# Optimization experiments

Hardware: AMD Instinct MI355X
Metric: run time of the kernel (lower is better)

## Reference

```python
import jax, jax.numpy as jnp
from jax import lax

D_MODEL = 2048
BATCH = 8
SEQ = 4096
DEPTH = 4
DEC_BATCH = 4
DEC_SEQ = 2048

GRID_W = 64
ATT_WIDTH = D_MODEL // 2
RWKV_WIDTH = D_MODEL - ATT_WIDTH
ATT_HEAD_DIM = 128
ATT_HEADS = ATT_WIDTH // ATT_HEAD_DIM
RWKV_HEAD_DIM = 64
RWKV_HEADS = RWKV_WIDTH // RWKV_HEAD_DIM
NA_ROWS = 8
NA_COLS = 16
DECAY_LORA = 64
AAA_LORA = 64
MV_LORA = 32
GATE_LORA = 64
D_FF = 4 * D_MODEL
IN_WIDTH = 3 * ATT_WIDTH + 3 * RWKV_WIDTH
NORM_EPS = 1e-6
GN_EPS = 64e-5


def rmsnorm(x, g):
    xf = x.astype(jnp.float32)
    y = xf * lax.rsqrt(jnp.mean(xf * xf, axis=-1, keepdims=True) + NORM_EPS)
    return (y * g.astype(jnp.float32)).astype(x.dtype)


def token_shift(u, mu):
    prev = jnp.pad(u[:, :-1], ((0, 0), (1, 0), (0, 0)))
    nxt = jnp.pad(u[:, 1:], ((0, 0), (0, 1), (0, 0)))
    return u + mu[0] * (prev - u) + mu[1] * (nxt - u)


def neighbourhood_attention(q, k, v, rpb):
    B, T, H, Dh = q.shape
    rows = T // GRID_W
    wr = min(NA_ROWS, rows)
    qg = q.reshape(B, rows, GRID_W, H, Dh)
    kg = k.reshape(B, rows, GRID_W, H, Dh)
    vg = v.reshape(B, rows, GRID_W, H, Dh)
    cols = jnp.arange(GRID_W)
    col_start = jnp.clip(cols - NA_COLS // 2, 0, GRID_W - NA_COLS)
    col_idx = col_start[:, None] + jnp.arange(NA_COLS)[None, :]
    dc = col_idx - cols[:, None]
    scale = ATT_HEAD_DIM ** -0.5

    def row_block(r):
        rs = jnp.clip(r - wr // 2, 0, rows - wr)
        q_r = lax.dynamic_index_in_dim(qg, r, axis=1, keepdims=False)
        k_w = lax.dynamic_slice_in_dim(kg, rs, wr, axis=1)
        v_w = lax.dynamic_slice_in_dim(vg, rs, wr, axis=1)
        k_sel = k_w[:, :, col_idx]
        v_sel = v_w[:, :, col_idx]
        dr = rs + jnp.arange(wr) - r
        bias = rpb[:, (dr + NA_ROWS - 1)[None, :, None], (dc + NA_COLS - 1)[:, None, :]]
        s = jnp.einsum('bqhd,bwqchd->bhqwc', q_r, k_sel).astype(jnp.float32) * scale
        s = s + bias.astype(jnp.float32)[None]
        p = jax.nn.softmax(s.reshape(B, H, GRID_W, wr * NA_COLS), axis=-1)
        p = p.reshape(B, H, GRID_W, wr, NA_COLS).astype(v.dtype)
        return jnp.einsum('bhqwc,bwqchd->bqhd', p, v_sel)

    out = lax.map(row_block, jnp.arange(rows))
    return jnp.moveaxis(out, 0, 1).reshape(B, T, H, Dh)


def wkv_scan(r, w, k, v, a, b, reverse):
    f32 = jnp.float32
    B, T, H, N = r.shape
    xs = tuple(jnp.moveaxis(u.astype(f32), 1, 0) for u in (r, w, k, v, a, b))

    def step(S, inp):
        r_t, w_t, k_t, v_t, a_t, b_t = inp
        sa = jnp.einsum('bhij,bhj->bhi', S, a_t)
        S = S * w_t[:, :, None, :] + sa[..., None] * b_t[:, :, None, :] + v_t[..., None] * k_t[:, :, None, :]
        return S, jnp.einsum('bhij,bhj->bhi', S, r_t)

    S0 = jnp.zeros((B, H, N, N), f32)
    _, y = lax.scan(step, S0, xs, reverse=reverse)
    return jnp.moveaxis(y, 0, 1)


def heads(u):
    return u.reshape(u.shape[:-1] + (RWKV_HEADS, RWKV_HEAD_DIM))


def rwkv_time_mix(h, r, k, v, v_first, mu_rkv, mu_x, w0, w1, w2, a0, a1, a2, g1, g2,
                  k_k, k_a, r_k, ln_w, ln_b, vres):
    f32 = jnp.float32
    B, T, _ = h.shape
    r = token_shift(r, mu_rkv[0])
    k = token_shift(k, mu_rkv[1])
    v = token_shift(v, mu_rkv[2])
    xw = token_shift(h, mu_x[0])
    xa = token_shift(h, mu_x[1])
    xg = token_shift(h, mu_x[2])
    if vres is None:
        v_first = v
    else:
        mu_v, v0, v1, v2 = vres
        xv = token_shift(h, mu_v)
        v = v + (v_first - v) * jax.nn.sigmoid(v0 + (xv @ v1) @ v2)
    w_log = w0[:, None, None, :] + jnp.einsum('ebtr,erc->ebtc', jnp.tanh(jnp.einsum('btd,edr->ebtr', xw, w1)), w2)
    decay = jnp.exp(-jnp.exp(-jax.nn.softplus(-w_log.astype(f32)) - 0.5))
    a = jax.nn.sigmoid(a0[:, None, None, :] + jnp.einsum('ebtr,erc->ebtc', jnp.einsum('btd,edr->ebtr', xa, a1), a2))
    g = jax.nn.sigmoid(xg @ g1) @ g2
    kk = heads((k * k_k).astype(f32))
    kk = kk * lax.rsqrt(jnp.maximum(jnp.sum(kk * kk, axis=-1, keepdims=True), 1e-24))
    k_dir = k[None] * (1.0 + (a - 1.0) * k_a)
    rh = heads(r)
    vh = heads(v)
    y = jnp.zeros((B, T, RWKV_HEADS, RWKV_HEAD_DIM), f32)
    for d, reverse in ((0, False), (1, True)):
        kd = heads(k_dir[d])
        ad = heads(a[d]).astype(f32)
        y = y + wkv_scan(rh, heads(decay[d]), kd, vh, -kk, kk * ad, reverse)
        y = y + (jnp.sum(rh * kd * r_k, axis=-1, keepdims=True) * vh).astype(f32)
    mean = jnp.mean(y, axis=-1, keepdims=True)
    var = jnp.mean(jnp.square(y - mean), axis=-1, keepdims=True)
    y = ((y - mean) * lax.rsqrt(var + GN_EPS)).reshape(B, T, RWKV_WIDTH)
    y = (y * ln_w.astype(f32) + ln_b.astype(f32)).astype(h.dtype)
    return y * g, v_first


def trunk(x, c, w_ada, b_ada, g_pre_mix, g_post_mix, g_pre_ffn, g_post_ffn, w_in, rpb,
          g_att_out, mu_rkv, mu_x, w0, w1, w2, a0, a1, a2, g1, g2, mu_v, v0, v1, v2,
          k_k, k_a, r_k, ln_x_w, ln_x_b, w_out, w_ffn1, w_ffn2):
    B, T, _ = x.shape
    A, R = ATT_WIDTH, RWKV_WIDTH
    cs = jax.nn.silu(c)
    v_first = None
    for l in range(DEPTH):
        mod = (cs @ w_ada[l] + b_ada[l])[:, None, :]
        sh1, sc1, gt1, sh2, sc2, gt2 = jnp.split(mod, 6, axis=-1)
        h = rmsnorm(x, g_pre_mix[l]) * (1.0 + sc1) + sh1
        proj = h @ w_in[l]
        qa, ka, va, rr, kr, vr = jnp.split(proj, [A, 2 * A, 3 * A, 3 * A + R, 3 * A + 2 * R], axis=-1)
        att = neighbourhood_attention(qa.reshape(B, T, ATT_HEADS, ATT_HEAD_DIM),
                                      ka.reshape(B, T, ATT_HEADS, ATT_HEAD_DIM),
                                      va.reshape(B, T, ATT_HEADS, ATT_HEAD_DIM), rpb[l])
        att = rmsnorm(att.reshape(B, T, A), g_att_out[l])
        vres = None if l == 0 else (mu_v[l - 1], v0[l - 1], v1[l - 1], v2[l - 1])
        rw, v_first = rwkv_time_mix(h, rr, kr, vr, v_first, mu_rkv[l], mu_x[l], w0[l], w1[l], w2[l],
                                    a0[l], a1[l], a2[l], g1[l], g2[l], k_k[l], k_a[l], r_k[l],
                                    ln_x_w[l], ln_x_b[l], vres)
        mix = jnp.concatenate([att, rw], axis=-1) @ w_out[l]
        x = x + gt1 * rmsnorm(mix, g_post_mix[l])
        h2 = rmsnorm(x, g_pre_ffn[l]) * (1.0 + sc2) + sh2
        f = jnp.square(jax.nn.relu(h2 @ w_ffn1[l])) @ w_ffn2[l]
        x = x + gt2 * rmsnorm(f, g_post_ffn[l])
    return x


def setup_inputs(seed: int = 0) -> dict:
    key = jax.random.key(seed)
    ks = jax.random.split(key, 40)
    f32 = jnp.float32
    L, D, A, R = DEPTH, D_MODEL, ATT_WIDTH, RWKV_WIDTH

    def nrm(k, shape, scale):
        return jax.random.normal(k, shape, f32) * scale

    def gain(k, shape):
        return 1.0 + 0.02 * jax.random.normal(k, shape, f32)

    def uni(k, shape, lo, hi):
        return jax.random.uniform(k, shape, f32, minval=lo, maxval=hi)

    return {
        "x_prompt": nrm(ks[0], (BATCH, SEQ, D), 1.0),
        "x_sample": nrm(ks[1], (DEC_BATCH, DEC_SEQ, D), 1.0),
        "c_prompt": nrm(ks[2], (BATCH, D), 1.0),
        "c_sample": nrm(ks[3], (DEC_BATCH, D), 1.0),
        "w_ada": nrm(ks[4], (L, D, 6 * D), 0.5 * D ** -0.5),
        "b_ada": nrm(ks[5], (L, 6 * D), 0.02),
        "g_pre_mix": gain(ks[6], (L, D)),
        "g_post_mix": gain(ks[7], (L, D)),
        "g_pre_ffn": gain(ks[8], (L, D)),
        "g_post_ffn": gain(ks[9], (L, D)),
        "w_in": nrm(ks[10], (L, D, IN_WIDTH), D ** -0.5),
        "rpb": nrm(ks[11], (L, ATT_HEADS, 2 * NA_ROWS - 1, 2 * NA_COLS - 1), 0.5),
        "g_att_out": gain(ks[12], (L, A)),
        "mu_rkv": uni(ks[13], (L, 3, 2, R), 0.0, 0.5),
        "mu_x": uni(ks[14], (L, 3, 2, D), 0.0, 0.5),
        "w0": uni(ks[15], (L, 2, R), -5.0, -1.0),
        "w1": nrm(ks[16], (L, 2, D, DECAY_LORA), D ** -0.5),
        "w2": nrm(ks[17], (L, 2, DECAY_LORA, R), 0.3 * DECAY_LORA ** -0.5),
        "a0": nrm(ks[18], (L, 2, R), 0.5),
        "a1": nrm(ks[19], (L, 2, D, AAA_LORA), D ** -0.5),
        "a2": nrm(ks[20], (L, 2, AAA_LORA, R), 0.3 * AAA_LORA ** -0.5),
        "g1": nrm(ks[21], (L, D, GATE_LORA), D ** -0.5),
        "g2": nrm(ks[22], (L, GATE_LORA, R), GATE_LORA ** -0.5),
        "mu_v": uni(ks[23], (L - 1, 2, D), 0.0, 0.5),
        "v0": nrm(ks[24], (L - 1, R), 0.5),
        "v1": nrm(ks[25], (L - 1, D, MV_LORA), D ** -0.5),
        "v2": nrm(ks[26], (L - 1, MV_LORA, R), 0.3 * MV_LORA ** -0.5),
        "k_k": 0.85 + 0.1 * jax.random.normal(ks[27], (L, R), f32),
        "k_a": 1.0 + 0.05 * jax.random.normal(ks[28], (L, R), f32),
        "r_k": nrm(ks[29], (L, RWKV_HEADS, RWKV_HEAD_DIM), 0.1),
        "ln_x_w": gain(ks[30], (L, R)),
        "ln_x_b": nrm(ks[31], (L, R), 0.02),
        "w_out": nrm(ks[32], (L, A + R, D), (A + R) ** -0.5),
        "w_ffn1": nrm(ks[33], (L, D, D_FF), D ** -0.5),
        "w_ffn2": nrm(ks[34], (L, D_FF, D), D_FF ** -0.5),
    }


def reference(x_prompt, x_sample, c_prompt, c_sample, w_ada, b_ada, g_pre_mix, g_post_mix,
              g_pre_ffn, g_post_ffn, w_in, rpb, g_att_out, mu_rkv, mu_x, w0, w1, w2, a0, a1, a2,
              g1, g2, mu_v, v0, v1, v2, k_k, k_a, r_k, ln_x_w, ln_x_b, w_out, w_ffn1, w_ffn2):
    y_prompt = trunk(x_prompt, c_prompt, w_ada, b_ada, g_pre_mix, g_post_mix, g_pre_ffn, g_post_ffn,
                     w_in, rpb, g_att_out, mu_rkv, mu_x, w0, w1, w2, a0, a1, a2, g1, g2, mu_v, v0, v1, v2,
                     k_k, k_a, r_k, ln_x_w, ln_x_b, w_out, w_ffn1, w_ffn2)
    y_sample = trunk(x_sample, c_sample, w_ada, b_ada, g_pre_mix, g_post_mix, g_pre_ffn, g_post_ffn,
                     w_in, rpb, g_att_out, mu_rkv, mu_x, w0, w1, w2, a0, a1, a2, g1, g2, mu_v, v0, v1, v2,
                     k_k, k_a, r_k, ln_x_w, ln_x_b, w_out, w_ffn1, w_ffn2)
    return (y_prompt, y_sample)
```

## Files before the change

kernel.hip:

```cpp
#include <hip/hip_runtime.h>
#include <cstdio>
#include <cstdint>

#ifndef MK_LAUNCH_PER_PHASE
#define MK_LAUNCH_PER_PHASE 0
#define MK_PROBE_REP -1
#define MK_PREP_PROBE 0
#endif
namespace pg8 {
#define PG8_LAS __attribute__((address_space(3)))
typedef unsigned short bf16_t;
typedef short bf16x8 __attribute__((ext_vector_type(8)));
typedef float f32x4 __attribute__((ext_vector_type(4)));
typedef unsigned u32x4 __attribute__((ext_vector_type(4)));
constexpr int BM = 256, BK = 64, HALF = 128, HTB = HALF * BK * 2  , STAGE_BYTES = 8 * HTB, NXCD = 8, WGM = 4;

__host__ __device__ __forceinline__ int lds_byte(int r, int c) { const int st = (r >> 4) * 2 + (c >> 5), rr = r & 15, cc = c & 31, ob = rr * 64 + cc * 2; return st * 1024 + (ob ^ (((ob >> 9) & 1) << 5)); }
__host__ __device__ __forceinline__ void stage_rc(int b, int& R, int& C) { const int st = b / 1024, sb = b % 1024, swz = sb ^ (((sb >> 9) & 1) << 5); R = (st >> 1) * 16 + swz / 64; C = (st & 1) * 32 + (swz % 64) / 2; }
__host__ __device__ __forceinline__ int perm32(int rho) { const int n = rho >> 4, i = rho & 15; return 8 * (i >> 2) + 4 * n + (i & 3); }

struct Unit { int pm, pn; };
struct Gemm { const bf16_t* A; const bf16_t* Bt; int M, N, K; };

struct StaticOrder {
// ... 688 lines not shown
            bf16* obase = mixin + (size_t)(m0 + 64 * (wave >> 1) + 32 * qh) * D + head * 128;
            u32x4 orow[8];
#pragma unroll
            for (int i = 0; i < 8; ++i) { const int p = i * 64 + lane, row = p >> 4, ch = p & 15; orow[i] = *(const LAS u32x4*)(ost + row * 272 + ch * 16); }
            __builtin_amdgcn_sched_barrier(0);
#pragma unroll
            for (int i = 0; i < 8; ++i) { const int p = i * 64 + lane, row = p >> 4, ch = p & 15; *(u32x4*)(obase + (size_t)row * D + ch * 8) = orow[i]; }
        }
    }
}
#define MFMA16(a, b, c) __builtin_amdgcn_mfma_f32_16x16x32_bf16((a), (b), (c), 0, 0, 0)
constexpr int ACT_LD = 360;
constexpr int PP_OFF = 46080;
enum { PP_MUR0 = 0, PP_MUR1, PP_MUK0, PP_MUK1, PP_MUV0, PP_MUV1, PP_W00, PP_W01, PP_A00, PP_A01, PP_V0, PP_KK, PP_KA, PP_RK };
DI void phase_prep(CArgs& a, LAS unsigned char* lds, int l, int tid, int lane, int wave, int G) {
    const bf16* rcg = (const bf16*)(a.ws + WS_RBUF);
    const bf16* lb = (const bf16*)(a.ws + WS_LORA);
    LAS bf16* act = (LAS bf16*)lds;
    LAS float* prm = (LAS float*)(lds + PP_OFF);
    const bf16* lup = (const bf16*)(a.ws + WS_LUP) + (size_t)l * LUP_LAYER;
    unsigned short* o_r = (unsigned short*)(a.ws + WS_QKV); unsigned short* o_k = o_r + PLANE; unsigned short* o_v = o_k + PLANE;
    unsigned short* o_lw = (unsigned short*)(a.ws + WS_HB);
    unsigned short* o_a = (unsigned short*)(a.ws + WS_EX);
    unsigned short* o_g = (unsigned short*)(a.ws + WS_G);
    unsigned short* vfirst = (unsigned short*)(a.ws + WS_VFIRST);
    float* o_kn = (float*)(a.ws + WS_KN); float* o_bon = o_kn + (size_t)TOK * 16;
    const int fr = lane & 15, fq = lane >> 4;
    __syncthreads();
    {
        float pv[28];
#pragma unroll
        for (int k = 0; k < 28; ++k) { const int v = k >> 1, c = tid + 512 * (k & 1); float x;
            if (v < 6) x = a.in[I_MURKV][(size_t)(l * 3 + (v >> 1)) * 2048 + (v & 1) * 1024 + c];
            else if (v < 8) x = a.in[I_W0][(size_t)l * 2048 + (v - 6) * 1024 + c];
            else if (v < 10) x = a.in[I_A0][(size_t)l * 2048 + (v - 8) * 1024 + c];
            else if (v == 10) x = a.in[I_V0][(size_t)max(l - 1, 0) * 1024 + c];
            else if (v == 11) x = a.in[I_KK][(size_t)l * 1024 + c];
            else if (v == 12) x = a.in[I_KA][(size_t)l * 1024 + c];
            else x = a.in[I_RK][(size_t)l * 1024 + c];
            pv[k] = x; }
        __builtin_amdgcn_sched_barrier(0);
#pragma unroll
        for (int k = 0; k < 28; ++k) { const int v = k >> 1, c = tid + 512 * (k & 1); prm[v * 1024 + c] = (v == 10 && l == 0) ? 0.f : pv[k]; }
    }
    for (int tile = blockIdx.x; tile < TOK / 32; tile += G) {
        const int m0 = tile * 32; int s, t0, T; tokinfo(m0, s, t0, T);
        __syncthreads();
        {
            u32x4 aw[3], awp[3], awn[3];
#pragma unroll
            for (int k = 0; k < 3; ++k) { const int it = min(tid + 512 * k, 32 * 44 - 1), i = it / 44, c = 8 * (it % 44), m = m0 + i, t = t0 + i;
                const bf16* p0 = lb + (size_t)m * NLB + c;
                aw[k] = *(const u32x4*)p0; awp[k] = *(const u32x4*)(p0 + (t > 0 ? -NLB : 0) + LORA); awn[k] = *(const u32x4*)(p0 + (t < T - 1 ? NLB : 0) + 2 * LORA); }
            __builtin_amdgcn_sched_barrier(0);
#pragma unroll
            for (int k = 0; k < 3; ++k) { const int it = tid + 512 * k; if (it < 32 * 44) { const int i = it / 44, c = 8 * (it % 44), t = t0 + i;
                const u32x4 w = aw[k], wp = awp[k], wn = awn[k];
                const float pm = t > 0 ? 1.f : 0.f, nm = t < T - 1 ? 1.f : 0.f;
                float v[8];
#pragma unroll
                for (int j = 0; j < 4; ++j) { v[2 * j] = bflo(w[j]) + pm * bflo(wp[j]) + nm * bflo(wn[j]); v[2 * j + 1] = bfhi(w[j]) + pm * bfhi(wp[j]) + nm * bfhi(wn[j]); }
                if (c < 128) {
#pragma unroll
                    for (int j = 0; j < 8; ++j) v[j] = tanhf_(v[j]); }
                else if (c >= 256 && c < 320) {
#pragma unroll
                    for (int j = 0; j < 8; ++j) v[j] = sigmoidf_(v[j]); }
                u32x4 ow; ow.x = pkbf(v[0], v[1]); ow.y = pkbf(v[2], v[3]); ow.z = pkbf(v[4], v[5]); ow.w = pkbf(v[6], v[7]);
                *(LAS u32x4*)(act + i * ACT_LD + c) = ow; } }
        }
        __syncthreads();
        LAS float* hpart = (LAS float*)(lds + PP_OFF + 57344) + wave * 192;
#pragma unroll 1
        for (int hc = 0; hc < 4; ++hc) {
            const int hp = hc >> 1, cgl = hc & 1, cg = hc;
            const int cbase = 128 * wave + 32 * cg, c0 = cbase + 8 * fq;
            const int wrow0 = cbase + 8 * (fr >> 2) + (fr & 3);
            bf16x8 wf[6][2][2];
#pragma unroll
            for (int mm = 0; mm < 6; ++mm) { const bf16* wt = lup + (mm < 2 ? LUP_W2 + mm * 65536 : mm < 4 ? LUP_A2 + (mm - 2) * 65536 : mm == 4 ? LUP_G2 : LUP_V2); const int kw = (mm == 5) ? 32 : 64;
#pragma unroll
                for (int ks = 0; ks < (mm == 5 ? 1 : 2); ++ks)
#pragma unroll
                    for (int n = 0; n < 2; ++n) wf[mm][ks][n] = *(const bf16x8*)(wt + (size_t)(wrow0 + 4 * n) * kw + 32 * ks + 8 * fq); }
#pragma unroll 1
            for (int tb = 0; tb < 2; ++tb) {
            const int i = 16 * tb + fr, m = m0 + i, t = t0 + i;
            u32x4 cur[10];
            const size_t ob = ((size_t)(4 * wave + cg) * TOK + m) * 32 + 8 * fq;
            {   const bf16* rp_ = rcg + ob; const int tp_ = t > 0 ? -32 : 0, tn_ = t < T - 1 ? 32 : 0;
                cur[0] = *(const u32x4*)rp_; cur[1] = *(const u32x4*)(rp_ + PLANE); cur[2] = *(const u32x4*)(rp_ + 2 * PLANE);
                cur[3] = *(const u32x4*)(rp_ + tp_); cur[4] = *(const u32x4*)(rp_ + tp_ + PLANE); cur[5] = *(const u32x4*)(rp_ + tp_ + 2 * PLANE);
                cur[6] = *(const u32x4*)(rp_ + tn_); cur[7] = *(const u32x4*)(rp_ + tn_ + PLANE); cur[8] = *(const u32x4*)(rp_ + tn_ + 2 * PLANE);
                cur[9] = l > 0 ? __builtin_nontemporal_load((const u32x4*)(vfirst + ob)) : (u32x4){0u, 0u, 0u, 0u}; }
            float pss = 0.f, pb0 = 0.f, pb1 = 0.f;
            const LAS bf16* arow = act + i * ACT_LD + 8 * fq;
#define LUP(name, mm) f32x4 name[2] = {(f32x4){0.f, 0.f, 0.f, 0.f}, (f32x4){0.f, 0.f, 0.f, 0.f}}; { _Pragma("unroll") for (int ks_ = 0; ks_ < ((mm) == 5 ? 1 : 2); ++ks_) { const bf16x8 af_ = *(const LAS bf16x8*)(arow + 64 * (mm) + 32 * ks_); \
                _Pragma("unroll") for (int n_ = 0; n_ < 2; ++n_) name[n_] = MFMA16(wf[mm][ks_][n_], af_, name[n_]); } }
            const LAS float* pp = prm + c0;
#define PRM8(name, vi_) float name[8]; { const f32x4 x0_ = *(const LAS f32x4*)(pp + (vi_) * 1024), x1_ = *(const LAS f32x4*)(pp + (vi_) * 1024 + 4); \
                name[0] = x0_[0]; name[1] = x0_[1]; name[2] = x0_[2]; name[3] = x0_[3]; name[4] = x1_[0]; name[5] = x1_[1]; name[6] = x1_[2]; name[7] = x1_[3]; }
#define BF8(dst, src, msk) float dst[8]; { _Pragma("unroll") for (int j_ = 0; j_ < 4; ++j_) { dst[2 * j_] = (msk) * bflo(src[j_]); dst[2 * j_ + 1] = (msk) * bfhi(src[j_]); } }
#define ST8H(ptr, arr_) do { u32x4 w_; w_[0] = pkh2(arr_[0], arr_[1]); w_[1] = pkh2(arr_[2], arr_[3]); w_[2] = pkh2(arr_[4], arr_[5]); w_[3] = pkh2(arr_[6], arr_[7]); __builtin_nontemporal_store(w_, (u32x4*)(ptr)); } while (0)
            const float pm = t > 0 ? 1.f : 0.f, nm = t < T - 1 ? 1.f : 0.f;
            float rr[8], kk[8];
            {   PRM8(m0_, PP_MUR0) PRM8(m1_, PP_MUR1) BF8(c_, cur[0], 1.f) BF8(p_, cur[3], pm) BF8(n_, cur[6], nm)
#pragma unroll
                for (int j = 0; j < 8; ++j) rr[j] = c_[j] + m0_[j] * (p_[j] - c_[j]) + m1_[j] * (n_[j] - c_[j]);
                ST8H(o_r + ob, rr); }
            {   PRM8(m0_, PP_MUK0) PRM8(m1_, PP_MUK1) BF8(c_, cur[1], 1.f) BF8(p_, cur[4], pm) BF8(n_, cur[7], nm)
#pragma unroll
                for (int j = 0; j < 8; ++j) kk[j] = c_[j] + m0_[j] * (p_[j] - c_[j]) + m1_[j] * (n_[j] - c_[j]);
                ST8H(o_k + ob, kk); }
            {   float vv[8]; PRM8(m0_, PP_MUV0) PRM8(m1_, PP_MUV1) BF8(c_, cur[2], 1.f) BF8(p_, cur[5], pm) BF8(n_, cur[8], nm)
#pragma unroll
                for (int j = 0; j < 8; ++j) vv[j] = c_[j] + m0_[j] * (p_[j] - c_[j]) + m1_[j] * (n_[j] - c_[j]);
                if (l == 0) { ST8H(vfirst + ob, vv); }
                else { PRM8(v0_, PP_V0) LUP(accv, 5)
#pragma unroll
                    for (int j = 0; j < 8; ++j) { const float f = (j & 1) ? hhi(cur[9][j >> 1]) : hlo(cur[9][j >> 1]); const float gte = sigmoidf_(v0_[j] + accv[j >> 2][j & 3]); vv[j] = vv[j] + (f - vv[j]) * gte; } }
                ST8H(o_v + ob, vv); }
            {   PRM8(ka_, PP_KA) PRM8(rk_, PP_RK)
#pragma unroll
                for (int d = 0; d < 2; ++d) { float lw[8], av[8]; PRM8(w0_, PP_W00 + d) PRM8(a0_, PP_A00 + d) LUP(accw, d) LUP(acca, 2 + d)
#pragma unroll
                    for (int j = 0; j < 8; ++j) { lw[j] = -0.6065306597126334f * sigmoidf_(w0_[j] + accw[j >> 2][j & 3]); av[j] = sigmoidf_(a0_[j] + acca[j >> 2][j & 3]);
                        const float pbv = rr[j] * (kk[j] * (1.0f + (av[j] - 1.0f) * ka_[j])) * rk_[j]; if (d == 0) pb0 += pbv; else pb1 += pbv; }
                    ST8H(o_lw + (size_t)d * PLANE + ob, lw); ST8H(o_a + (size_t)d * PLANE + ob, av); } }
            { LUP(accg, 4) u32x4 w; w.x = pkh2(accg[0][0], accg[0][1]); w.y = pkh2(accg[0][2], accg[0][3]); w.z = pkh2(accg[1][0], accg[1][1]); w.w = pkh2(accg[1][2], accg[1][3]);
              __builtin_nontemporal_store(w, (u32x4*)(o_g + ob)); }
            {   PRM8(kkp_, PP_KK)
#pragma unroll
                for (int j = 0; j < 8; ++j) { const float x = kk[j] * kkp_[j]; pss += x * x; } }
#undef PRM8
#undef BF8
#undef ST8H
#undef LUP
            {   float q0 = pss, q1 = pb0, q2 = pb1;
                q0 += __shfl_xor(q0, 16); q0 += __shfl_xor(q0, 32); q1 += __shfl_xor(q1, 16); q1 += __shfl_xor(q1, 32); q2 += __shfl_xor(q2, 16); q2 += __shfl_xor(q2, 32);
                LAS float* hq = hpart + (tb * 16 + fr) * 3;
                if (cgl == 0) { if (lane < 16) { hq[0] = q0; hq[1] = q1; hq[2] = q2; } }
                else if (lane < 16) { q0 += hq[0]; q1 += hq[1]; q2 += hq[2];
                    const size_t o = (size_t)m * 16 + 2 * wave + hp; o_kn[o] = __builtin_amdgcn_rsqf(fmaxf(q0, 1e-24f)); o_bon[o] = q1; o_bon[(size_t)TOK * 16 + o] = q2; } }
            }
        }
    }
}

constexpr int NAT_LD = 144, NAT_ARR = 32 * NAT_LD, CHM_LD = 80, CHM_ARR = 64 * CHM_LD;
constexpr int NAT_ALL = 4 * NAT_ARR, CHM_ALL = 4 * CHM_ARR, NC_BUF = NAT_ALL + CHM_ALL;
constexpr int O_RAW = 0, O_BUF = 20480;
template <int DB> struct SlotMap { static constexpr int O_SM = O_BUF + DB * NC_BUF, O_FLAG = O_SM + DB * 512, BYTES = O_FLAG + 64; };
constexpr int SLOT0 = SlotMap<2>::BYTES, SLOT1 = SlotMap<1>::BYTES;
enum { F_RAW = 0, F_ST0 = 1, F_ST1 = 2, F_CONS = 3 };
DI bf16x8 packc(const f32x16& x, int s) { u32x4 p; p.x = pkbf(x[8 * s + 0], x[8 * s + 1]); p.y = pkbf(x[8 * s + 2], x[8 * s + 3]); p.z = pkbf(x[8 * s + 4], x[8 * s + 5]); p.w = pkbf(x[8 * s + 6], x[8 * s + 7]); return __builtin_bit_cast(bf16x8, p); }
DI void spin_ge(volatile LAS unsigned* f, unsigned v) { unsigned sp = 0; while (*f < v && ++sp < (1u << 24)) __builtin_amdgcn_s_sleep(1); asm volatile("" ::: "memory"); }
DI bf16x8 ld_perm(const LAS unsigned char* row, int s, int h) {
    const s16x4 lo = *(const LAS s16x4*)(row + 2 * (16 * s + 4 * h)), hi = *(const LAS s16x4*)(row + 2 * (16 * s + 8 + 4 * h));
    return __builtin_shufflevector(lo, hi, 0, 1, 2, 3, 4, 5, 6, 7);
}
DI void scan_dma(const unsigned short* const (&src)[5], LAS unsigned char* raw, size_t tokoff, int d, int lane) {
    int tl = lane >> 3, pc = (lane & 7) * 8; asm volatile("" : "+v"(tl), "+v"(pc));
#pragma unroll
    for (int rg = 0; rg < 4; ++rg) { const int R = 8 * rg + tl; const size_t lo = ((size_t)(pc >> 5) * TOK + tokoff + (size_t)(d ? 31 - R : R)) * 32 + (pc & 31);
#pragma unroll
        for (int arr = 0; arr < 5; ++arr)
            __builtin_amdgcn_global_load_lds((const unsigned*)(src[arr] + lo), (LAS unsigned*)(raw + (arr * 32 + rg * 8) * 128), 16, 0, 0); }
}
DI float scan_stage(const LAS unsigned char* raw, LAS unsigned char* nat, LAS unsigned char* chm, const LAS float* kns, int lane, int o0, int o1, float E, float kkc, float kac) {
    const LAS unsigned short* rw = (const LAS unsigned short*)raw + lane;
#pragma unroll 1
    for (int o = o0; o < o1; ++o) {
        const LAS unsigned short* ro = rw + (8 * o) * 64;
        unsigned short xr[8], xk[8], xv[8], xl[8], xa[8];
#pragma unroll
        for (int e8 = 0; e8 < 8; ++e8) { xr[e8] = ro[(0 * 32 + e8) * 64]; xk[e8] = ro[(1 * 32 + e8) * 64]; xv[e8] = ro[(2 * 32 + e8) * 64]; xl[e8] = ro[(3 * 32 + e8) * 64]; xa[e8] = ro[(4 * 32 + e8) * 64]; }
        const f32x4 kn0 = *(const LAS f32x4*)(kns + 8 * o), kn1 = *(const LAS f32x4*)(kns + 8 * o + 4);
        __builtin_amdgcn_sched_barrier(0);
        unsigned pa[4][4];
        float ha[4] = {0.f, 0.f, 0.f, 0.f};
        LAS unsigned short* npo = (LAS unsigned short*)(nat + (8 * o) * NAT_LD) + lane;
#pragma unroll
        for (int e8 = 0; e8 < 8; ++e8) {
            const float r = h2f(xr[e8]), k = h2f(xk[e8]), v = h2f(xv[e8]), lw = h2f(xl[e8]), av = h2f(xa[e8]);
            const float Ep = E; E = E * __expf(lw); const float iE = __builtin_amdgcn_rcpf(E);
            const float kkn = k * kkc * (e8 < 4 ? kn0[e8 & 3] : kn1[e8 & 3]);
            const float kd = k * (1.0f + (av - 1.0f) * kac);
            const float bvec = kkn * av, at = -kkn * Ep, bh = bvec * iE, kh = kd * iE, rt = r * E;
            const unsigned w01 = pkbf(bh, kh), w23 = pkbf(at, rt);
            LAS unsigned short* np_ = npo + e8 * (NAT_LD / 2);
            np_[0] = (unsigned short)w01; np_[NAT_ARR / 2] = (unsigned short)(w01 >> 16); np_[2 * (NAT_ARR / 2)] = (unsigned short)w23; np_[3 * (NAT_ARR / 2)] = (unsigned short)(w23 >> 16);
            if ((e8 & 1) == 0) { ha[0] = at; ha[1] = v; ha[2] = bh; ha[3] = kh; }
            else { pa[0][e8 >> 1] = pkbf(ha[0], at); pa[1][e8 >> 1] = pkbf(ha[1], v); pa[2][e8 >> 1] = pkbf(ha[2], bh); pa[3][e8 >> 1] = pkbf(ha[3], kh); }
        }
#pragma unroll
        for (int ar = 0; ar < 4; ++ar) *(LAS u32x4*)(chm + ar * CHM_ARR + lane * CHM_LD + 16 * o) = (u32x4){pa[ar][0], pa[ar][1], pa[ar][2], pa[ar][3]};
    }
    return E;
}
DI void scan_decode(int unit, int& s, int& hh, int& d) { if (unit < 256) { s = unit >> 5; hh = (unit >> 1) & 15; d = unit & 1; } else { const int uu = unit - 256; s = 8 + (uu >> 5); hh = (uu >> 1) & 15; d = uu & 1; } }
template <int DB> DI void scan_helper(CArgs& a, LAS unsigned char* sm, int l, int unit, int lane, int hsel) {
    int s, hh, d; scan_decode(unit, s, hh, d);
    const int T = seq_len(s), mbase = seq_start(s), ch = hh * 64 + lane, nchunk = T >> 5;
    const unsigned short* i_r = (const unsigned short*)(a.ws + WS_QKV);
    const unsigned short* const src[5] = {i_r, i_r + PLANE, i_r + 2 * PLANE, (const unsigned short*)(a.ws + WS_HB) + (size_t)d * PLANE, (const unsigned short*)(a.ws + WS_EX) + (size_t)d * PLANE};
    const float* g_kn = (const float*)(a.ws + WS_KN) + hh; const float* g_bon = g_kn + (size_t)(1 + d) * TOK * 16;
    const float kkc = a.in[I_KK][l * 1024 + ch], kac = a.in[I_KA][l * 1024 + ch];
    asm volatile("" : "+s"(sm));
    LAS unsigned char* raw = sm + O_RAW;
    volatile LAS unsigned* flg = (volatile LAS unsigned*)(sm + SlotMap<DB>::O_FLAG);
    float knv = 0.f, bnv = 0.f;
    if (hsel == 0) { scan_dma(src, raw, (size_t)2 * hh * TOK + (size_t)(mbase + (d ? T - 32 : 0)), d, lane);
        const size_t o = (size_t)(mbase + (d ? T - 1 - (lane & 31) : (lane & 31))) * 16; knv = g_kn[o]; bnv = g_bon[o];
        asm volatile("s_waitcnt vmcnt(0)" ::: "memory"); }
#pragma unroll 1
    for (int n = 0; n < nchunk; ++n) {
        const int b = (DB == 2) ? (n & 1) : 0;
        LAS unsigned char* nat = sm + O_BUF + b * NC_BUF; LAS unsigned char* chm = nat + NAT_ALL;
        LAS float* ecv = (LAS float*)(sm + SlotMap<DB>::O_SM + b * 512); LAS float* bon = ecv + 64; LAS float* kns = ecv + 96;
        if (hsel == 0) {
            if (n + 1 > DB) spin_ge(flg + F_CONS, (unsigned)(n + 1 - DB));
            { int ln = lane; asm volatile("" : "+v"(ln)); if (ln < 32) { kns[ln] = knv; bon[ln] = bnv; } }
            asm volatile("s_waitcnt lgkmcnt(0)" ::: "memory");
            if (lane == 0) flg[F_RAW] = (unsigned)(n + 1);
            (void)scan_stage(raw, nat, chm, kns, lane, 0, 2, 1.0f, kkc, kac);
            asm volatile("s_waitcnt lgkmcnt(0)" ::: "memory");
            if (lane == 0) flg[F_ST0] = (unsigned)(n + 1);
            spin_ge(flg + F_ST1, (unsigned)(n + 1));
            if (n + 1 < nchunk) { scan_dma(src, raw, (size_t)2 * hh * TOK + (size_t)(mbase + (d ? T - 32 * (n + 2) : 32 * (n + 1))), d, lane);
                const size_t o = (size_t)(mbase + (d ? T - 32 * (n + 1) - 1 - (lane & 31) : 32 * (n + 1) + (lane & 31))) * 16; knv = g_kn[o]; bnv = g_bon[o];
                asm volatile("s_waitcnt vmcnt(0)" ::: "memory"); }
        } else {
            spin_ge(flg + F_RAW, (unsigned)(n + 1));
            const LAS unsigned short* rw = (const LAS unsigned short*)raw + lane;
            float lam = 0.f; unsigned short xl[16];
#pragma unroll
            for (int t = 0; t < 16; ++t) xl[t] = rw[(3 * 32 + t) * 64];
#pragma unroll
            for (int t = 0; t < 16; ++t) lam += h2f(xl[t]);
            const float E = scan_stage(raw, nat, chm, kns, lane, 2, 4, __expf(lam), kkc, kac);
            ecv[lane] = E;
            asm volatile("s_waitcnt lgkmcnt(0)" ::: "memory");
            if (lane == 0) flg[F_ST1] = (unsigned)(n + 1);
        }
    }
}
#define ZERO16(x) do { _Pragma("unroll") for (int _i = 0; _i < 16; ++_i) (x)[_i] = 0.f; } while (0)
template <int DB> DI void scan_unit(CArgs& a, LAS unsigned char* sm, int l, int unit, int lane) {
    int s, hh, d; scan_decode(unit, s, hh, d);
    const int T = seq_len(s), mbase = seq_start(s), nchunk = T >> 5;
    unsigned short* yout = (unsigned short*)(a.ws + WS_RBUF) + (size_t)d * PLANE;
    asm volatile("" : "+s"(sm));
    volatile LAS unsigned* flg = (volatile LAS unsigned*)(sm + SlotMap<DB>::O_FLAG);
    f32x16 ST[2][2];
#pragma unroll
    for (int x = 0; x < 2; ++x)
#pragma unroll
        for (int y = 0; y < 2; ++y) ZERO16(ST[x][y]);
#pragma unroll 1
    for (int c = 0; c < nchunk; ++c) {
        const int tok0 = d ? T - 32 * (c + 1) : 32 * c;
        const int b = (DB == 2) ? (c & 1) : 0;
        const LAS unsigned char* nat = sm + O_BUF + b * NC_BUF; const LAS unsigned char* chm = nat + NAT_ALL;
        const LAS float* ecv = (const LAS float*)(sm + SlotMap<DB>::O_SM + b * 512); const LAS float* bon = ecv + 64;
        spin_ge(flg + F_ST0, (unsigned)(c + 1)); spin_ge(flg + F_ST1, (unsigned)(c + 1));
        int lq = lane; asm volatile("" : "+v"(lq)); const int rq = lq & 31, h = lq >> 5;
        const LAS unsigned char* natr = nat + rq * NAT_LD + 16 * h;
#define NATF(arr, ks) (*(const LAS bf16x8*)(natr + (arr) * NAT_ARR + 32 * (ks)))
#define CHMROW(arr, blk) (chm + (arr) * CHM_ARR + (32 * (blk) + rq) * CHM_LD)
#define CHMF(arr, blk, ks) (*(const LAS bf16x8*)(CHMROW(arr, blk) + 32 * (ks) + 16 * h))
        f32x16 Tm, UakT, Wrb, Wrk;
        ZERO16(UakT); ZERO16(Wrb); ZERO16(Wrk);
        {
            f32x16 Nm, NT, TT;
            ZERO16(Nm); ZERO16(NT);
#pragma unroll
            for (int ks = 0; ks < 4; ++ks) { const bf16x8 fb = NATF(0, ks), fa = NATF(2, ks); Nm = MFMA32(fb, fa, Nm); NT = MFMA32(fa, fb, NT); }
#pragma unroll
            for (int i = 0; i < 16; ++i) { const int row = (i & 3) + 8 * (i >> 2) + 4 * h; Nm[i] = row < rq ? Nm[i] : 0.f; NT[i] = rq < row ? NT[i] : 0.f; Tm[i] = Nm[i] + (row == rq ? 1.f : 0.f); TT[i] = NT[i] + (row == rq ? 1.f : 0.f); }
#pragma unroll
            for (int st = 0; st < 4; ++st) {
                const bf16x8 pN0 = packc(Nm, 0), pN1 = packc(Nm, 1), pT0 = packc(NT, 0), pT1 = packc(NT, 1);
                f32x16 N2; ZERO16(N2); N2 = MFMA32(pT0, pN0, N2); N2 = MFMA32(pT1, pN1, N2);
                f32x16 N2T; ZERO16(N2T);
                if (st < 3) { N2T = MFMA32(pN0, pT0, N2T); N2T = MFMA32(pN1, pT1, N2T); }
                { const bf16x8 fb = NATF(0, st), fk = NATF(1, st), fa = NATF(2, st), fr = NATF(3, st);
                  UakT = MFMA32(fa, fk, UakT); Wrb = MFMA32(fb, fr, Wrb); Wrk = MFMA32(fk, fr, Wrk); }
                const bf16x8 pM0 = packc(N2, 0), pM1 = packc(N2, 1), pU0 = packc(TT, 0), pU1 = packc(TT, 1);
                Tm = MFMA32(pU0, pM0, Tm); Tm = MFMA32(pU1, pM1, Tm);
                if (st < 3) { TT = MFMA32(pM0, pU0, TT); TT = MFMA32(pM1, pU1, TT); Nm = N2; NT = N2T; }
            }
        }
        f32x16 Z[2];
        {   f32x16 X, P[2];
            const float bnc = bon[rq];
#pragma unroll
            for (int i = 0; i < 16; ++i) { const int row = (i & 3) + 8 * (i >> 2) + 4 * h; UakT[i] = rq < row ? UakT[i] : 0.f; Wrb[i] = row <= rq ? Wrb[i] : 0.f; Wrk[i] = row <= rq ? Wrk[i] : 0.f; if (row == rq) Wrk[i] += bnc; }
            const bf16x8 pT0 = packc(Tm, 0), pT1 = packc(Tm, 1);
            ZERO16(X); X = MFMA32(packc(UakT, 0), pT0, X); X = MFMA32(packc(UakT, 1), pT1, X);
            const bf16x8 pX0 = packc(X, 0), pX1 = packc(X, 1);
#pragma unroll
            for (int b2 = 0; b2 < 2; ++b2) { ZERO16(P[b2]); ZERO16(Z[b2]);
                P[b2] = MFMA32(ld_perm(CHMROW(0, b2), 0, h), pT0, P[b2]); P[b2] = MFMA32(ld_perm(CHMROW(0, b2), 1, h), pT1, P[b2]);
                Z[b2] = MFMA32(pX0, ld_perm(CHMROW(1, b2), 0, h), Z[b2]); Z[b2] = MFMA32(pX1, ld_perm(CHMROW(1, b2), 1, h), Z[b2]); }
#pragma unroll
            for (int jb = 0; jb < 2; ++jb) { const bf16x8 p0 = packc(P[jb], 0), p1 = packc(P[jb], 1);
#pragma unroll
                for (int ib = 0; ib < 2; ++ib) { Z[ib] = MFMA32(p0, packc(ST[jb][ib], 0), Z[ib]); Z[ib] = MFMA32(p1, packc(ST[jb][ib], 1), Z[ib]); } }
        }
        {   f32x16 Y[2];
            const bf16x8 pK0 = packc(Wrk, 0), pK1 = packc(Wrk, 1), pW0 = packc(Wrb, 0), pW1 = packc(Wrb, 1);
            const LAS unsigned char* rrow = nat + 3 * NAT_ARR + rq * NAT_LD;
#pragma unroll
            for (int ib = 0; ib < 2; ++ib) { ZERO16(Y[ib]);
                Y[ib] = MFMA32(pK0, ld_perm(CHMROW(1, ib), 0, h), Y[ib]); Y[ib] = MFMA32(pK1, ld_perm(CHMROW(1, ib), 1, h), Y[ib]);
                Y[ib] = MFMA32(pW0, packc(Z[ib], 0), Y[ib]); Y[ib] = MFMA32(pW1, packc(Z[ib], 1), Y[ib]);
#pragma unroll
                for (int jb = 0; jb < 2; ++jb) { Y[ib] = MFMA32(ld_perm(rrow + 64 * jb, 0, h), packc(ST[jb][ib], 0), Y[ib]); Y[ib] = MFMA32(ld_perm(rrow + 64 * jb, 1, h), packc(ST[jb][ib], 1), Y[ib]); } }
#pragma unroll
            for (int ib = 0; ib < 2; ++ib)
#pragma unroll
                for (int i = 0; i < 16; ++i) { const int tau = (i & 3) + 8 * (i >> 2) + 4 * h; const int tok = tok0 + (d ? 31 - tau : tau);
                    yout[(size_t)(mbase + tok) * 1024 + hh * 64 + 32 * ib + rq] = (unsigned short)pkbf(Y[ib][i], 0.f); }
        }
        {
#pragma unroll
            for (int ib = 0; ib < 2; ++ib) { const bf16x8 pZ0 = packc(Z[ib], 0), pZ1 = packc(Z[ib], 1);
#pragma unroll
                for (int jc = 0; jc < 2; ++jc) {
                    ST[jc][ib] = MFMA32(ld_perm(CHMROW(2, jc), 0, h), pZ0, ST[jc][ib]); ST[jc][ib] = MFMA32(ld_perm(CHMROW(2, jc), 1, h), pZ1, ST[jc][ib]);
                    ST[jc][ib] = MFMA32(CHMF(3, jc, 0), CHMF(1, ib, 0), ST[jc][ib]); ST[jc][ib] = MFMA32(CHMF(3, jc, 1), CHMF(1, ib, 1), ST[jc][ib]); } }
#pragma unroll
            for (int jc = 0; jc < 2; ++jc)
#pragma unroll
                for (int g4 = 0; g4 < 4; ++g4) { const f32x4 e = *(const LAS f32x4*)(ecv + 32 * jc + 8 * g4 + 4 * h);
#pragma unroll
                    for (int ib = 0; ib < 2; ++ib) { ST[jc][ib][4 * g4 + 0] *= e.x; ST[jc][ib][4 * g4 + 1] *= e.y; ST[jc][ib][4 * g4 + 2] *= e.z; ST[jc][ib][4 * g4 + 3] *= e.w; } }
        }
#undef NATF
#undef CHMROW
#undef CHMF
        asm volatile("s_waitcnt lgkmcnt(0)" ::: "memory");
        if (lane == 0) flg[F_CONS] = (unsigned)(c + 1);
    }
}
DI void phase_scan(CArgs& a, LAS unsigned char* lds, int l, int lane, int wave, int G) {
    LAS unsigned char* sm1 = lds + SLOT0;
    if (wave == 0 && lane < 16) ((LAS unsigned*)(lds + SlotMap<2>::O_FLAG))[lane] = 0u;
    if (wave == 1 && lane < 16) ((LAS unsigned*)(sm1 + SlotMap<1>::O_FLAG))[lane] = 0u;
    __syncthreads();
    const bool has1 = blockIdx.x < 128;
    const int nbg = G + (G - 128) * 3;
    if (wave == 0) scan_unit<2>(a, lds, l, blockIdx.x, lane);
    else if (wave == 2) scan_helper<2>(a, lds, l, blockIdx.x, lane, 0);
    else if (wave == 3) scan_helper<2>(a, lds, l, blockIdx.x, lane, 1);
    else if (wave == 4) { }
    else if (wave == 5) background_weights(a, l, (LAS float*)(lds + SLOT0 + SLOT1), blockIdx.x, nbg, lane);
    else if (has1) { if (wave == 1) scan_unit<1>(a, sm1, l, 256 + blockIdx.x, lane); else if (wave == 6) scan_helper<1>(a, sm1, l, 256 + blockIdx.x, lane, 0); else scan_helper<1>(a, sm1, l, 256 + blockIdx.x, lane, 1); }
    else { const int q = wave == 1 ? 0 : wave == 6 ? 1 : 2; background_weights(a, l, (LAS float*)(sm1 + q * 4224), G + (blockIdx.x - 128) * 3 + q, nbg, lane); }
}


DI void phase_post(CArgs& a, int l, int lane, int wave, int G) {
    const unsigned short* y0 = (const unsigned short*)(a.ws + WS_RBUF); const unsigned short* y1 = y0 + PLANE;
    unsigned short* mx = (unsigned short*)(a.ws + WS_MIXIN);
    const unsigned short* gbuf = (const unsigned short*)(a.ws + WS_G) + (size_t)(lane >> 3) * TOK * 32 + 4 * (lane & 7);
    const float* ssq = (const float*)(a.ws + WS_SSQ);
    f32x4 lnw[4], lnb[4];
#pragma unroll
    for (int j = 0; j < 4; ++j) { const int c = 4 * (lane + 64 * j); lnw[j] = *(const f32x4*)(a.in[I_LNW] + l * 1024 + c); lnb[j] = *(const f32x4*)(a.in[I_LNB] + l * 1024 + c); }
    u32x2 ny0[4], ny1[4]; f32x4 ns0, ns1; u32x2 ng[4];
#define POST_LOAD(mm_) do { _Pragma("unroll") for (int j = 0; j < 4; ++j) { ny0[j] = __builtin_nontemporal_load((const u32x2*)(y0 + (size_t)(mm_) * 1024) + lane + 64 * j); ny1[j] = __builtin_nontemporal_load((const u32x2*)(y1 + (size_t)(mm_) * 1024) + lane + 64 * j); \
            ng[j] = __builtin_nontemporal_load((const u32x2*)(gbuf + ((size_t)8 * j * TOK + (mm_)) * 32)); } \
            ns0 = *(const f32x4*)(ssq + (size_t)(mm_) * 8); ns1 = *(const f32x4*)(ssq + (size_t)(mm_) * 8 + 4); } while (0)
    int m = blockIdx.x * 8 + wave;
    if (m < TOK) POST_LOAD(m);
#pragma unroll 1
    for (; m < TOK; m += G * 8) {
        f32x4 y[4]; u32x2 g[4]; const f32x4 s0 = ns0, s1 = ns1;
#pragma unroll
        for (int j = 0; j < 4; ++j) { y[j] = (f32x4){bflo(ny0[j].x) + bflo(ny1[j].x), bfhi(ny0[j].x) + bfhi(ny1[j].x), bflo(ny0[j].y) + bflo(ny1[j].y), bfhi(ny0[j].y) + bfhi(ny1[j].y)}; g[j] = ng[j]; }
        if (m + G * 8 < TOK) POST_LOAD(m + G * 8);
        const float irs = __builtin_sqrtf(((s0.x + s0.y) + (s0.z + s0.w) + (s1.x + s1.y) + (s1.z + s1.w)) * (1.0f / 1024.0f) + NORM_EPS);
#pragma unroll
        for (int j = 0; j < 4; ++j) {
            float sum = (y[j].x + y[j].y) + (y[j].z + y[j].w);
            sum = DPP_ROR_ADD(sum, 8); sum = DPP_ROR_ADD(sum, 4); sum = DPP_ROR_ADD(sum, 2); sum = DPP_ROR_ADD(sum, 1);
            const float mean = sum * (1.0f / 64.0f);
            const f32x4 dv = y[j] - mean;
            float sq = (dv.x * dv.x + dv.y * dv.y) + (dv.z * dv.z + dv.w * dv.w);
            sq = DPP_ROR_ADD(sq, 8); sq = DPP_ROR_ADD(sq, 4); sq = DPP_ROR_ADD(sq, 2); sq = DPP_ROR_ADD(sq, 1);
            const float rstd = __builtin_amdgcn_rsqf(sq * (1.0f / 64.0f) + GN_EPS);
            const f32x4 o = (dv * rstd * lnw[j] + lnb[j]) * ((f32x4){hlo(g[j].x), hhi(g[j].x), hlo(g[j].y), hhi(g[j].y)} * irs);
// ... 151 lines not shown
```

Before: 18.21 ms.

## Issue next-chunk scan DMA before stage compute by copying raw tile to registers

The RWKV scan helper waves now load their whole raw LDS slice into registers up front. A new flag signals once the second helper has copied its half, so the next chunk's global-to-LDS DMA can start before the stage math runs instead of after both stages finish. This overlaps global load latency with the per-chunk preprocessing. The cost is higher register pressure from holding two staged tiles per wave, plus an extra spin handshake.

```diff
diff --git a/kernel.hip b/kernel.hip
--- a/kernel.hip
+++ b/kernel.hip
@@ -864,7 +864,7 @@
 constexpr int O_RAW = 0, O_BUF = 20480;
 template <int DB> struct SlotMap { static constexpr int O_SM = O_BUF + DB * NC_BUF, O_FLAG = O_SM + DB * 512, BYTES = O_FLAG + 64; };
 constexpr int SLOT0 = SlotMap<2>::BYTES, SLOT1 = SlotMap<1>::BYTES;
-enum { F_RAW = 0, F_ST0 = 1, F_ST1 = 2, F_CONS = 3 };
+enum { F_RAW = 0, F_ST0 = 1, F_ST1 = 2, F_CONS = 3, F_CP1 = 4 };
 DI bf16x8 packc(const f32x16& x, int s) { u32x4 p; p.x = pkbf(x[8 * s + 0], x[8 * s + 1]); p.y = pkbf(x[8 * s + 2], x[8 * s + 3]); p.z = pkbf(x[8 * s + 4], x[8 * s + 5]); p.w = pkbf(x[8 * s + 6], x[8 * s + 7]); return __builtin_bit_cast(bf16x8, p); }
 DI void spin_ge(volatile LAS unsigned* f, unsigned v) { unsigned sp = 0; while (*f < v && ++sp < (1u << 24)) __builtin_amdgcn_s_sleep(1); asm volatile("" ::: "memory"); }
 DI bf16x8 ld_perm(const LAS unsigned char* row, int s, int h) {
@@ -879,35 +879,32 @@
         for (int arr = 0; arr < 5; ++arr)
             __builtin_amdgcn_global_load_lds((const unsigned*)(src[arr] + lo), (LAS unsigned*)(raw + (arr * 32 + rg * 8) * 128), 16, 0, 0); }
 }
-DI float scan_stage(const LAS unsigned char* raw, LAS unsigned char* nat, LAS unsigned char* chm, const LAS float* kns, int lane, int o0, int o1, float E, float kkc, float kac) {
-    const LAS unsigned short* rw = (const LAS unsigned short*)raw + lane;
-#pragma unroll 1
-    for (int o = o0; o < o1; ++o) {
-        const LAS unsigned short* ro = rw + (8 * o) * 64;
-        unsigned short xr[8], xk[8], xv[8], xl[8], xa[8];
-#pragma unroll
-        for (int e8 = 0; e8 < 8; ++e8) { xr[e8] = ro[(0 * 32 + e8) * 64]; xk[e8] = ro[(1 * 32 + e8) * 64]; xv[e8] = ro[(2 * 32 + e8) * 64]; xl[e8] = ro[(3 * 32 + e8) * 64]; xa[e8] = ro[(4 * 32 + e8) * 64]; }
-        const f32x4 kn0 = *(const LAS f32x4*)(kns + 8 * o), kn1 = *(const LAS f32x4*)(kns + 8 * o + 4);
-        __builtin_amdgcn_sched_barrier(0);
-        unsigned pa[4][4];
-        float ha[4] = {0.f, 0.f, 0.f, 0.f};
-        LAS unsigned short* npo = (LAS unsigned short*)(nat + (8 * o) * NAT_LD) + lane;
-#pragma unroll
-        for (int e8 = 0; e8 < 8; ++e8) {
-            const float r = h2f(xr[e8]), k = h2f(xk[e8]), v = h2f(xv[e8]), lw = h2f(xl[e8]), av = h2f(xa[e8]);
-            const float Ep = E; E = E * __expf(lw); const float iE = __builtin_amdgcn_rcpf(E);
-            const float kkn = k * kkc * (e8 < 4 ? kn0[e8 & 3] : kn1[e8 & 3]);
-            const float kd = k * (1.0f + (av - 1.0f) * kac);
-            const float bvec = kkn * av, at = -kkn * Ep, bh = bvec * iE, kh = kd * iE, rt = r * E;
-            const unsigned w01 = pkbf(bh, kh), w23 = pkbf(at, rt);
-            LAS unsigned short* np_ = npo + e8 * (NAT_LD / 2);
-            np_[0] = (unsigned short)w01; np_[NAT_ARR / 2] = (unsigned short)(w01 >> 16); np_[2 * (NAT_ARR / 2)] = (unsigned short)w23; np_[3 * (NAT_ARR / 2)] = (unsigned short)(w23 >> 16);
-            if ((e8 & 1) == 0) { ha[0] = at; ha[1] = v; ha[2] = bh; ha[3] = kh; }
-            else { pa[0][e8 >> 1] = pkbf(ha[0], at); pa[1][e8 >> 1] = pkbf(ha[1], v); pa[2][e8 >> 1] = pkbf(ha[2], bh); pa[3][e8 >> 1] = pkbf(ha[3], kh); }
-        }
-#pragma unroll
-        for (int ar = 0; ar < 4; ++ar) *(LAS u32x4*)(chm + ar * CHM_ARR + lane * CHM_LD + 16 * o) = (u32x4){pa[ar][0], pa[ar][1], pa[ar][2], pa[ar][3]};
-    }
+struct StageRaw { unsigned short xr[8], xk[8], xv[8], xl[8], xa[8]; };
+DI void stage_load(const LAS unsigned char* raw, int lane, int o, StageRaw& X) {
+    const LAS unsigned short* ro = (const LAS unsigned short*)raw + lane + (8 * o) * 64;
+#pragma unroll
+    for (int e8 = 0; e8 < 8; ++e8) { X.xr[e8] = ro[(0 * 32 + e8) * 64]; X.xk[e8] = ro[(1 * 32 + e8) * 64]; X.xv[e8] = ro[(2 * 32 + e8) * 64]; X.xl[e8] = ro[(3 * 32 + e8) * 64]; X.xa[e8] = ro[(4 * 32 + e8) * 64]; }
+}
+DI float stage_compute(const StageRaw& X, LAS unsigned char* nat, LAS unsigned char* chm, const LAS float* kns, int lane, int o, float E, float kkc, float kac) {
+    const f32x4 kn0 = *(const LAS f32x4*)(kns + 8 * o), kn1 = *(const LAS f32x4*)(kns + 8 * o + 4);
+    unsigned pa[4][4];
+    float ha[4] = {0.f, 0.f, 0.f, 0.f};
+    LAS unsigned short* npo = (LAS unsigned short*)(nat + (8 * o) * NAT_LD) + lane;
+#pragma unroll
+    for (int e8 = 0; e8 < 8; ++e8) {
+        const float r = h2f(X.xr[e8]), k = h2f(X.xk[e8]), v = h2f(X.xv[e8]), lw = h2f(X.xl[e8]), av = h2f(X.xa[e8]);
+        const float Ep = E; E = E * __expf(lw); const float iE = __builtin_amdgcn_rcpf(E);
+        const float kkn = k * kkc * (e8 < 4 ? kn0[e8 & 3] : kn1[e8 & 3]);
+        const float kd = k * (1.0f + (av - 1.0f) * kac);
+        const float bvec = kkn * av, at = -kkn * Ep, bh = bvec * iE, kh = kd * iE, rt = r * E;
+        const unsigned w01 = pkbf(bh, kh), w23 = pkbf(at, rt);
+        LAS unsigned short* np_ = npo + e8 * (NAT_LD / 2);
+        np_[0] = (unsigned short)w01; np_[NAT_ARR / 2] = (unsigned short)(w01 >> 16); np_[2 * (NAT_ARR / 2)] = (unsigned short)w23; np_[3 * (NAT_ARR / 2)] = (unsigned short)(w23 >> 16);
+        if ((e8 & 1) == 0) { ha[0] = at; ha[1] = v; ha[2] = bh; ha[3] = kh; }
+        else { pa[0][e8 >> 1] = pkbf(ha[0], at); pa[1][e8 >> 1] = pkbf(ha[1], v); pa[2][e8 >> 1] = pkbf(ha[2], bh); pa[3][e8 >> 1] = pkbf(ha[3], kh); }
+    }
+#pragma unroll
+    for (int ar = 0; ar < 4; ++ar) *(LAS u32x4*)(chm + ar * CHM_ARR + lane * CHM_LD + 16 * o) = (u32x4){pa[ar][0], pa[ar][1], pa[ar][2], pa[ar][3]};
     return E;
 }
 DI void scan_decode(int unit, int& s, int& hh, int& d) { if (unit < 256) { s = unit >> 5; hh = (unit >> 1) & 15; d = unit & 1; } else { const int uu = unit - 256; s = 8 + (uu >> 5); hh = (uu >> 1) & 15; d = uu & 1; } }
@@ -935,22 +932,27 @@
             { int ln = lane; asm volatile("" : "+v"(ln)); if (ln < 32) { kns[ln] = knv; bon[ln] = bnv; } }
             asm volatile("s_waitcnt lgkmcnt(0)" ::: "memory");
             if (lane == 0) flg[F_RAW] = (unsigned)(n + 1);
-            (void)scan_stage(raw, nat, chm, kns, lane, 0, 2, 1.0f, kkc, kac);
+            StageRaw X0, X1; stage_load(raw, lane, 0, X0); stage_load(raw, lane, 1, X1);
+            asm volatile("s_waitcnt lgkmcnt(0)" ::: "memory");
+            spin_ge(flg + F_CP1, (unsigned)(n + 1));
+            if (n + 1 < nchunk) { scan_dma(src, raw, (size_t)2 * hh * TOK + (size_t)(mbase + (d ? T - 32 * (n + 2) : 32 * (n + 1))), d, lane);
+                const size_t o = (size_t)(mbase + (d ? T - 32 * (n + 1) - 1 - (lane & 31) : 32 * (n + 1) + (lane & 31))) * 16; knv = g_kn[o]; bnv = g_bon[o]; }
+            { float E = stage_compute(X0, nat, chm, kns, lane, 0, 1.0f, kkc, kac); __builtin_amdgcn_sched_barrier(0); (void)stage_compute(X1, nat, chm, kns, lane, 1, E, kkc, kac); }
             asm volatile("s_waitcnt lgkmcnt(0)" ::: "memory");
             if (lane == 0) flg[F_ST0] = (unsigned)(n + 1);
-            spin_ge(flg + F_ST1, (unsigned)(n + 1));
-            if (n + 1 < nchunk) { scan_dma(src, raw, (size_t)2 * hh * TOK + (size_t)(mbase + (d ? T - 32 * (n + 2) : 32 * (n + 1))), d, lane);
-                const size_t o = (size_t)(mbase + (d ? T - 32 * (n + 1) - 1 - (lane & 31) : 32 * (n + 1) + (lane & 31))) * 16; knv = g_kn[o]; bnv = g_bon[o];
-                asm volatile("s_waitcnt vmcnt(0)" ::: "memory"); }
+            asm volatile("s_waitcnt vmcnt(0)" ::: "memory");
         } else {
             spin_ge(flg + F_RAW, (unsigned)(n + 1));
             const LAS unsigned short* rw = (const LAS unsigned short*)raw + lane;
             float lam = 0.f; unsigned short xl[16];
 #pragma unroll
             for (int t = 0; t < 16; ++t) xl[t] = rw[(3 * 32 + t) * 64];
+            StageRaw X2, X3; stage_load(raw, lane, 2, X2); stage_load(raw, lane, 3, X3);
+            asm volatile("s_waitcnt lgkmcnt(0)" ::: "memory");
+            if (lane == 0) flg[F_CP1] = (unsigned)(n + 1);
 #pragma unroll
             for (int t = 0; t < 16; ++t) lam += h2f(xl[t]);
-            const float E = scan_stage(raw, nat, chm, kns, lane, 2, 4, __expf(lam), kkc, kac);
+            float E = stage_compute(X2, nat, chm, kns, lane, 2, __expf(lam), kkc, kac); __builtin_amdgcn_sched_barrier(0); E = stage_compute(X3, nat, chm, kns, lane, 3, E, kkc, kac);
             ecv[lane] = E;
             asm volatile("s_waitcnt lgkmcnt(0)" ::: "memory");
             if (lane == 0) flg[F_ST1] = (unsigned)(n + 1);
```

Result: no change. 18.21 ms (-0.0%).
